# Kernel tuning notes

Measured on AMD Instinct MI355X. Metric: run time of the kernel, lower is better.

Reference implementation:

```python
"""Hybrid decoder layer: parallel RG-LRU branch and DSA-indexed sparse attention branch, merged by per-channel sigmoid gates (Griffin-style), followed by a causal ConvFFN; DeepNorm post-normalisation.

Inputs:  x (BATCH, SEQ, D_MODEL) float32, per-layer weights stacked on a leading DEPTH axis,
         one T5 relative-position bias table (REL_BUCKETS, N_HEADS) shared by all layers.
Output:  (BATCH, SEQ, D_MODEL).
"""
import math
import jax, jax.numpy as jnp
from jax import lax
import numpy as np

D_MODEL = 2048
BATCH = 8
SEQ = 2048
DEPTH = 1

D_RNN = D_MODEL
LRU_BLOCKS = 16
LRU_BLOCK = D_RNN // LRU_BLOCKS
LRU_CONV = 4
LRU_C = 8.0
N_HEADS = 16
HEAD_DIM = 128
IDX_HEADS = 16
IDX_DIM = 64
TOPK_MAX = 256
Q_BLOCK = 128
REL_BUCKETS = 32
REL_MAX_DIST = 128
D_FF = 3 * D_MODEL
FFN_CONV = 3
LN_EPS = 1e-5
ALPHA = (2.0 * DEPTH) ** 0.25
BETA = (8.0 * DEPTH) ** -0.25

SPLITS = (D_RNN, D_RNN, N_HEADS * HEAD_DIM, HEAD_DIM, HEAD_DIM,
          IDX_HEADS * IDX_DIM, IDX_DIM, IDX_HEADS, D_MODEL, D_MODEL)
D_IN = sum(SPLITS)
OFFSETS = tuple(int(v) for v in np.cumsum(SPLITS)[:-1])


def layer_norm(x, g, b):
    xf = x.astype(jnp.float32)
    mu = jnp.mean(xf, axis=-1, keepdims=True)
    var = jnp.mean(jnp.square(xf - mu), axis=-1, keepdims=True)
    y = (xf - mu) * lax.rsqrt(var + LN_EPS) * g.astype(jnp.float32) + b.astype(jnp.float32)
    return y.astype(x.dtype)


def causal_dwconv(x, w, b):
    width = w.shape[0]
    S = x.shape[1]
    xp = jnp.pad(x, ((0, 0), (width - 1, 0), (0, 0)))
    y = b + xp[:, 0:S] * w[0]
    for j in range(1, width):
        y = y + xp[:, j:j + S] * w[j]
    return y


def t5_bucket(rel):
    max_exact = REL_BUCKETS // 2
    nf = jnp.maximum(rel, 1).astype(jnp.float32)
    large = max_exact + (jnp.log(nf / max_exact) / math.log(REL_MAX_DIST / max_exact)
                         * (REL_BUCKETS - max_exact)).astype(jnp.int32)
    large = jnp.minimum(large, REL_BUCKETS - 1)
    return jnp.where(rel < max_exact, rel, large)


def rg_lru(x, gate_a_w, gate_a_b, gate_x_w, gate_x_b, lam):
    B, S, _ = x.shape
    xb = x.reshape(B, S, LRU_BLOCKS, LRU_BLOCK)
    r = jax.nn.sigmoid(jnp.einsum('bsnj,njk->bsnk', xb, gate_a_w).reshape(B, S, D_RNN) + gate_a_b)
    i = jax.nn.sigmoid(jnp.einsum('bsnj,njk->bsnk', xb, gate_x_w).reshape(B, S, D_RNN) + gate_x_b)
    log_a = -LRU_C * r.astype(jnp.float32) * jax.nn.softplus(-lam.astype(jnp.float32))
    a = jnp.exp(log_a)
    mult = jnp.sqrt(-jnp.expm1(2.0 * log_a))
    first = (jnp.arange(S) == 0)[None, :, None]
    mult = jnp.where(first, 1.0, mult)
    u = mult * (i * x).astype(jnp.float32)

    def combine(left, right):
        a1, b1 = left
        a2, b2 = right
        return a1 * a2, a2 * b1 + b2

    _, h = lax.associative_scan(combine, (a, u), axis=1)
    return h.astype(x.dtype)


def sparse_attention(q, k, v, qi, ki, wi, rel_bias, top_k):
    B, S, H, Dh = q.shape
    nb = S // Q_BLOCK
    qi32 = qi.astype(jnp.float32)
    ki32 = ki.astype(jnp.float32)
    wi32 = wi.astype(jnp.float32) * (IDX_HEADS ** -0.5)
    key_pos = jnp.arange(S)

    def to_blocks(t):
        return jnp.moveaxis(t.reshape((B, nb, Q_BLOCK) + t.shape[2:]), 1, 0)

    q_blocks = to_blocks(q)
    qi_blocks = to_blocks(qi32)
    wi_blocks = to_blocks(wi32)
    t_blocks = jnp.arange(S, dtype=jnp.int32).reshape(nb, Q_BLOCK)
    gather = jax.vmap(lambda tb, ib: tb[ib])

    def block_fn(args):
        q_b, qi_b, w_b, t_b = args
        dots = jnp.einsum('bthd,bsd->bths', qi_b, ki32) * (IDX_DIM ** -0.5)
        score = jnp.einsum('bths,bth->bts', jax.nn.relu(dots), w_b)
        causal = key_pos[None, :] <= t_b[:, None]
        score = jnp.where(causal[None], score, -jnp.inf)
        _, idx = lax.top_k(score, top_k)
        valid = idx <= t_b[None, :, None]
        k_sel = gather(k, idx)
        v_sel = gather(v, idx)
        logits = jnp.einsum('bthd,btkd->bhtk', q_b, k_sel).astype(jnp.float32) * (Dh ** -0.5)
        rel = t_b[None, :, None] - idx
        bias = rel_bias[t5_bucket(rel)].astype(jnp.float32)
        logits = logits + jnp.transpose(bias, (0, 3, 1, 2))
        logits = jnp.where(valid[:, None], logits, -jnp.inf)
        p = jax.nn.softmax(logits, axis=-1).astype(v.dtype)
        return jnp.einsum('bhtk,btkd->bthd', p, v_sel)

    out = lax.map(block_fn, (q_blocks, qi_blocks, wi_blocks, t_blocks))
    return jnp.moveaxis(out, 0, 1).reshape(B, S, H * Dh)


def setup_inputs(seed: int = 0) -> dict:
    key = jax.random.key(seed)
    ks = jax.random.split(key, 24)

    def nrm(k, shape, scale):
        return jax.random.normal(k, shape, jnp.float32) * scale

    u = jax.random.uniform(ks[9], (DEPTH, D_RNN), jnp.float32, minval=0.9 ** 2, maxval=0.999 ** 2)
    lru_lambda = -jnp.log(jnp.expm1(-0.5 * jnp.log(u)))
    return {
        "x": nrm(ks[0], (BATCH, SEQ, D_MODEL), 1.0),
        "w_in": nrm(ks[1], (DEPTH, D_MODEL, D_IN), D_MODEL ** -0.5),
        "lru_conv_w": nrm(ks[2], (DEPTH, LRU_CONV, D_RNN), LRU_CONV ** -0.5),
        "lru_conv_b": nrm(ks[3], (DEPTH, D_RNN), 0.01),
        "lru_gate_a_w": nrm(ks[4], (DEPTH, LRU_BLOCKS, LRU_BLOCK, LRU_BLOCK), LRU_BLOCK ** -0.5),
        "lru_gate_a_b": nrm(ks[5], (DEPTH, D_RNN), 0.01),
        "lru_gate_x_w": nrm(ks[6], (DEPTH, LRU_BLOCKS, LRU_BLOCK, LRU_BLOCK), LRU_BLOCK ** -0.5),
        "lru_gate_x_b": nrm(ks[7], (DEPTH, D_RNN), 0.01),
        "lru_lambda": lru_lambda,
        "idx_knorm_g": 1.0 + nrm(ks[10], (DEPTH, IDX_DIM), 0.01),
        "idx_knorm_b": nrm(ks[11], (DEPTH, IDX_DIM), 0.01),
        "rel_bias": nrm(ks[12], (REL_BUCKETS, N_HEADS), 0.1),
        "w_proj_lru": nrm(ks[13], (DEPTH, D_RNN, D_MODEL), D_RNN ** -0.5),
        "w_proj_attn": nrm(ks[14], (DEPTH, N_HEADS * HEAD_DIM, D_MODEL), (N_HEADS * HEAD_DIM) ** -0.5),
        "w_out": nrm(ks[15], (DEPTH, D_MODEL, D_MODEL), D_MODEL ** -0.5 * BETA),
        "ln1_g": 1.0 + nrm(ks[16], (DEPTH, D_MODEL), 0.01),
        "ln1_b": nrm(ks[17], (DEPTH, D_MODEL), 0.01),
        "ffn_w_up": nrm(ks[18], (DEPTH, D_MODEL, 2 * D_FF), D_MODEL ** -0.5),
        "ffn_conv_w": nrm(ks[19], (DEPTH, FFN_CONV, 2 * D_FF), FFN_CONV ** -0.5),
        "ffn_conv_b": nrm(ks[20], (DEPTH, 2 * D_FF), 0.01),
        "ffn_w_down": nrm(ks[21], (DEPTH, D_FF, D_MODEL), D_FF ** -0.5 * BETA),
        "ln2_g": 1.0 + nrm(ks[22], (DEPTH, D_MODEL), 0.01),
        "ln2_b": nrm(ks[23], (DEPTH, D_MODEL), 0.01),
    }


def reference(x, w_in, lru_conv_w, lru_conv_b, lru_gate_a_w, lru_gate_a_b, lru_gate_x_w, lru_gate_x_b,
              lru_lambda, idx_knorm_g, idx_knorm_b, rel_bias, w_proj_lru, w_proj_attn, w_out,
              ln1_g, ln1_b, ffn_w_up, ffn_conv_w, ffn_conv_b, ffn_w_down, ln2_g, ln2_b):
    B, S, _ = x.shape
    top_k = min(TOPK_MAX, S // 4)
    h = x
    for l in range(DEPTH):
        proj = h @ w_in[l]
        lru_x, lru_g, q, k, v, qi, ki, wi, g_lru, g_att = jnp.split(proj, OFFSETS, axis=-1)
        lru_x = causal_dwconv(lru_x, lru_conv_w[l], lru_conv_b[l])
        y_lru = jax.nn.gelu(lru_g, approximate=True) * rg_lru(
            lru_x, lru_gate_a_w[l], lru_gate_a_b[l], lru_gate_x_w[l], lru_gate_x_b[l], lru_lambda[l])
        q = q.reshape(B, S, N_HEADS, HEAD_DIM)
        qi = qi.reshape(B, S, IDX_HEADS, IDX_DIM)
        ki = layer_norm(ki, idx_knorm_g[l], idx_knorm_b[l])
        y_att = sparse_attention(q, k, v, qi, ki, wi, rel_bias, top_k)
        merged = (jax.nn.sigmoid(g_lru) * (y_lru @ w_proj_lru[l])
                  + jax.nn.sigmoid(g_att) * (y_att @ w_proj_attn[l]))
        h = layer_norm(ALPHA * h + merged @ w_out[l], ln1_g[l], ln1_b[l])
        up = causal_dwconv(h @ ffn_w_up[l], ffn_conv_w[l], ffn_conv_b[l])
        up_g, up_v = jnp.split(up, 2, axis=-1)
        ffn = (jax.nn.gelu(up_g, approximate=True) * up_v) @ ffn_w_down[l]
        h = layer_norm(ALPHA * h + ffn, ln2_g[l], ln2_b[l])
    return h
```

## Files before the change

### kernel.hip

```cpp
#include <hip/hip_runtime.h>
#include <hip/hip_cooperative_groups.h>
#include <cstdio>
#include <cstdint>
namespace cg = cooperative_groups;
namespace pg8 {
#define PG8_LAS __attribute__((address_space(3)))
typedef unsigned short bf16_t;
typedef short bf16x8 __attribute__((ext_vector_type(8)));
typedef float f32x4 __attribute__((ext_vector_type(4)));
typedef unsigned u32x4 __attribute__((ext_vector_type(4)));
constexpr int BM = 256, BK = 64, HALF = 128, HTB = HALF * BK * 2  , STAGE_BYTES = 8 * HTB, NXCD = 8, WGM = 8;

__host__ __device__ __forceinline__ int lds_byte(int r, int c) { const int st = (r >> 4) * 2 + (c >> 5), rr = r & 15, cc = c & 31, ob = rr * 64 + cc * 2; return st * 1024 + (ob ^ (((ob >> 9) & 1) << 5)); }
__host__ __device__ __forceinline__ void stage_rc(int b, int& R, int& C) { const int st = b / 1024, sb = b % 1024, swz = sb ^ (((sb >> 9) & 1) << 5); R = (st >> 1) * 16 + swz / 64; C = (st & 1) * 32 + (swz % 64) / 2; }
__host__ __device__ __forceinline__ int perm32(int rho) { const int n = rho >> 4, i = rho & 15; return 8 * (i >> 2) + 4 * n + (i & 3); }

struct Unit { int pm, pn; };
struct Gemm { const bf16_t* A; const bf16_t* Bt; int M, N, K, lda; size_t aalt; };

struct StaticOrder {
    int nM, nN, nwg, G, c;
    __host__ __device__ void init(int M, int N, int G_, int c_) { nM = M / BM; nN = N / BM; nwg = nM * nN; G = G_; c = c_; }
    __host__ __device__ bool next(int i, Unit& u) const {
        const long L = (long)i * G + c; if (L >= nwg) return false;
// ... 251 lines not shown
        }
        if constexpr (ALIGN_EPI) { if (wr == 0) PG8_BAR; }
        if constexpr (!Epi::AFTER_DRAIN) { E(acc, cur, wr, wc, fr, fq); S.done(cur); }
        if (!has_next) break;
#pragma unroll
        for (int a = 0; a < 2; ++a)
#pragma unroll
            for (int b = 0; b < 2; ++b)
#pragma unroll
                for (int m = 0; m < 4; ++m)
#pragma unroll
                    for (int n = 0; n < 2; ++n) acc[a][b][m][n] = (f32x4){0.f, 0.f, 0.f, 0.f};
        cur = nxt; cA = nA; cB = nB; ++ui;
        if constexpr (ALIGN_EPI) { if (wr == 1) PG8_BAR; }
    }
    PG8_WAIT_V(0);
    if constexpr (!ALIGN_EPI) { if (wr == 0) PG8_BAR; }
    PG8_BAR;
    if constexpr (Epi::AFTER_DRAIN) { E.fused(acc, cur, wr, wc, fr, fq, lds, wid, lane); S.done(cur); }
#undef PG8_SA
#undef PG8_SB
#undef PG8_STAGE
#undef PG8_LDA
#undef PG8_LDB
#undef PG8_MMA
#undef PG8_WAIT_V
#undef PG8_WAIT_L
#undef PG8_BAR
#undef PG8_SCHED
}
}
#define LAS __attribute__((address_space(3)))
typedef unsigned short bf16;
typedef unsigned v4u __attribute__((ext_vector_type(4)));
typedef unsigned v2u __attribute__((ext_vector_type(2)));
typedef float f32x4 __attribute__((ext_vector_type(4)));
typedef float f32x16 __attribute__((ext_vector_type(16)));
typedef short bf16x8 __attribute__((ext_vector_type(8)));
typedef short v4i16_t __attribute__((ext_vector_type(4)));
constexpr int NB = 8, S_ = 2048, D_ = 2048, T_ = NB * S_;
constexpr int NP = 11776;
constexpr int NIN = 11600;
constexpr int C_LX = 0, C_LG = 2048, C_Q = 4096, C_K = 6144, C_V = 6272, C_QI = 6400, C_KI = 7424, C_WI = 7488, C_GL = 7680, C_GA = 9728;
constexpr int FF = 6144, FF2 = 12288;
constexpr float LN_EPS = 1e-5f;
constexpr float ALPHA = 1.189207115f;
constexpr size_t MiB = 1u << 20;
constexpr size_t WS_WINT = 0, WS_XB = 48 * MiB;
constexpr size_t WS_WLA = 0, WS_WOUT = 16 * MiB, WS_WUP = 24 * MiB, WS_WDN = 72 * MiB;
constexpr size_t WS_PROJ = 112 * MiB;
constexpr size_t WS_KIN = 480 * MiB;
constexpr size_t WS_H1B = 112 * MiB, WS_ACT = 176 * MiB, WS_HEAD = 368 * MiB, WS_TAIL = 400 * MiB;
constexpr size_t WS_CTL = 482 * MiB;
constexpr size_t WS_END = 483 * MiB;
constexpr int LDS_BYTES = 147456;

__device__ __forceinline__ float bf_lo(unsigned u) { return __uint_as_float(u << 16); }
__device__ __forceinline__ float bf_hi(unsigned u) { return __uint_as_float(u & 0xffff0000u); }
__device__ __forceinline__ float bf1(bf16 h) { return __uint_as_float(((unsigned)h) << 16); }
__device__ __forceinline__ unsigned f2bf(float f) { unsigned u = __float_as_uint(f); return (u + 0x7fffu + ((u >> 16) & 1u)) >> 16; }
__device__ __forceinline__ unsigned pk2(float lo, float hi) { return pg8::cvt_pk_bf16(lo, hi); }
__device__ __forceinline__ float sigmoidf_(float x) { return __builtin_amdgcn_rcpf(1.0f + __expf(-x)); }
__device__ __forceinline__ float gelu_t(float x) { const float e = __builtin_amdgcn_exp2f(-x * (2.3022082f + 0.10294324f * x * x)); return x * __builtin_amdgcn_rcpf(1.0f + e); }
__device__ __forceinline__ float wave_sum(float v) {
#pragma unroll
    for (int o = 1; o < 64; o <<= 1) v += __shfl_xor(v, o);
    return v;
}
#define XB_TMO      128
#define XB_XCNT(j)  (256  + 64 * (j))
#define XB_XSUB(j)  (1280 + 64 * (j))
#define XB_XGEN(j)  (2304 + 64 * (j))
#define XB_TOP      3328
#define XB_TOPGEN   3392
#define XCD_BAR_WORDS 3456
#define XB_SPIN_CAP (1u << 18)

__device__ __forceinline__ unsigned xb_ld(unsigned* p)              { return __hip_atomic_load(p, __ATOMIC_RELAXED, __HIP_MEMORY_SCOPE_AGENT); }
__device__ __forceinline__ unsigned xb_add(unsigned* p, unsigned v) { return __hip_atomic_fetch_add(p, v, __ATOMIC_RELAXED, __HIP_MEMORY_SCOPE_AGENT); }
__device__ __forceinline__ unsigned xb_xcc_id() { return (unsigned)__builtin_amdgcn_s_getreg((3 << 11) | 20) & 0xFu; }
#define XB_SPIN(cond, bar) do { unsigned _sp = 0; while (cond) { __builtin_amdgcn_s_sleep(1); \
    if ((++_sp & 255u) == 0u) { if (xb_ld(&(bar)[XB_TMO])) break; if (_sp > XB_SPIN_CAP) { atomicAdd(&(bar)[XB_TMO], 1u); break; } } } } while (0)

struct XcdBarrier {
    unsigned* bar; unsigned x;
    volatile LAS unsigned* st;
};

__device__ __forceinline__ XcdBarrier xcd_barrier_post(unsigned* bar, volatile LAS unsigned* st, int tid) {
    XcdBarrier b; b.bar = bar; b.x = xb_xcc_id(); b.st = st;
    if (tid == 0) (void)xb_add(&bar[XB_XCNT(b.x)], 1u);
    return b;
}
__device__ __forceinline__ void xcd_barrier_complete(unsigned* bar, unsigned x, unsigned& nloc, unsigned& nx) {
    const unsigned G = gridDim.x * gridDim.y * gridDim.z;
    unsigned sum, cnt, mine, sp = 0u;
    for (;;) {
        sum = 0u; cnt = 0u; mine = 0u;
#pragma unroll
        for (unsigned j = 0; j < 16; ++j) { const unsigned c = xb_ld(&bar[XB_XCNT(j)]); sum += c; cnt += (c > 0u) ? 1u : 0u; mine = (j == x) ? c : mine; }
        if (sum == G) break;
        __builtin_amdgcn_s_sleep(1);
        if ((++sp & 255u) == 0u) { if (xb_ld(&bar[XB_TMO])) break; if (sp > XB_SPIN_CAP) { atomicAdd(&bar[XB_TMO], 1u); break; } }
    }
    nloc = mine > 0u ? mine : 1u; nx = cnt > 0u ? cnt : 1u;
}

// ... 30 lines not shown
    float* out; unsigned char* ws;
};
template <class MapN>
__device__ __forceinline__ void transpose_item(const float* W, int N, bf16* WT, int ldk, int koff, LAS float* scr, int kb, int nb, int lane, MapN map) {
    const int k0 = 64 * kb, n0 = 32 * nb; const int c4 = lane & 7, nn = n0 + 4 * c4;
    f32x4 v[8];
#pragma unroll
    for (int i = 0; i < 8; ++i) { const int kk = 8 * i + (lane >> 3); v[i] = nn < N ? *(const f32x4*)(W + (size_t)(k0 + kk) * N + nn) : (f32x4){0.f, 0.f, 0.f, 0.f}; }
#pragma unroll
    for (int i = 0; i < 8; ++i) { const int kk = 8 * i + (lane >> 3); LAS float* d = scr + kk * 33 + 4 * c4; d[0] = v[i][0]; d[1] = v[i][1]; d[2] = v[i][2]; d[3] = v[i][3]; }
    asm volatile("s_waitcnt lgkmcnt(0)" ::: "memory");
    const int c = lane & 7;
#pragma unroll
    for (int j = 0; j < 4; ++j) { const int n = (lane >> 3) + 8 * j; const LAS float* s = scr + (8 * c) * 33 + n;
        v4u o; o.x = pk2(s[0 * 33], s[1 * 33]); o.y = pk2(s[2 * 33], s[3 * 33]); o.z = pk2(s[4 * 33], s[5 * 33]); o.w = pk2(s[6 * 33], s[7 * 33]);
        if (n0 + n < N) *(v4u*)(WT + (size_t)map(n0 + n) * ldk + koff + k0 + 8 * c) = o; }
    asm volatile("s_waitcnt lgkmcnt(0)" ::: "memory");
}
struct MapId { __device__ __forceinline__ int operator()(int n) const { return n; } };
struct MapPair { int sel; __device__ __forceinline__ int operator()(int n) const { return 512 * (n >> 8) + 256 * sel + (n & 255); } };
struct MapIn { __device__ __forceinline__ int operator()(int n) const { return n < 7504 ? n : n + 176; } };
struct MapUp { __device__ __forceinline__ int operator()(int n) const { const int v = n >= FF ? 1 : 0, j = n - v * FF; return 256 * (j >> 7) + 128 * v + (j & 127); } };

__device__ __forceinline__ void phase0(const P& p, LAS unsigned char* lds, int gw, int NGW, int lane, int wave) {
    LAS float* scr = (LAS float*)(lds + wave * 16384);
    bf16* winT = (bf16*)(p.ws + WS_WINT);
    constexpr int NBLK = (NIN + 31) / 32;
    for (int it = gw; it < 32 * NBLK; it += NGW) transpose_item(p.w_in, NIN, winT, D_, 0, scr, it / NBLK, it % NBLK, lane, MapIn());
    for (int i = gw * 64 + lane; i < 176 * D_ / 8; i += NGW * 64) *(v4u*)(winT + (size_t)7504 * D_ + (size_t)i * 8) = (v4u){0u, 0u, 0u, 0u};
    bf16* xb = (bf16*)(p.ws + WS_XB);
    {   const size_t NT = (size_t)NGW * 64, n8 = (size_t)T_ * D_ / 8;
        for (size_t i = (size_t)gw * 64 + lane; i < n8; i += 4 * NT) {
            f32x4 a[4], b[4];
#pragma unroll
            for (int q = 0; q < 4; ++q) { const size_t j = i + q * NT; if (j < n8) { a[q] = *(const f32x4*)(p.x + j * 8); b[q] = *(const f32x4*)(p.x + j * 8 + 4); } }
#pragma unroll
            for (int q = 0; q < 4; ++q) { const size_t j = i + q * NT; if (j < n8) { v4u o; o.x = pk2(a[q][0], a[q][1]); o.y = pk2(a[q][2], a[q][3]); o.z = pk2(b[q][0], b[q][1]); o.w = pk2(b[q][2], b[q][3]); *(v4u*)(xb + j * 8) = o; } }
        } }
}
__device__ __forceinline__ void phase15(const P& p, LAS unsigned char* lds, int gw, int NGW, int lane, int wave) {
    LAS float* scr = (LAS float*)(lds + wave * 16384);
    bf16* wla = (bf16*)(p.ws + WS_WLA); bf16* wout = (bf16*)(p.ws + WS_WOUT); bf16* wup = (bf16*)(p.ws + WS_WUP); bf16* wdn = (bf16*)(p.ws + WS_WDN);
    constexpr int I_SQ = 32 * 64, I_UP = 32 * (FF2 / 32), I_DN = (FF / 64) * 64;
    constexpr int NIT = 3 * I_SQ + I_UP + I_DN;
    for (int it = gw; it < NIT; it += NGW) {
        int r = it;
        if (r < I_SQ) { transpose_item(p.w_pl, D_, wla, D_, 0, scr, r / 64, r % 64, lane, MapPair{0}); continue; } r -= I_SQ;
        if (r < I_SQ) { transpose_item(p.w_pa, D_, wla, D_, 0, scr, r / 64, r % 64, lane, MapPair{1}); continue; } r -= I_SQ;
        if (r < I_SQ) { transpose_item(p.w_out, D_, wout, D_, 0, scr, r / 64, r % 64, lane, MapId()); continue; } r -= I_SQ;
        if (r < I_UP) { transpose_item(p.w_up, FF2, wup, D_, 0, scr, r / (FF2 / 32), r % (FF2 / 32), lane, MapUp()); continue; } r -= I_UP;
        transpose_item(p.w_dn, D_, wdn, FF, 0, scr, r / 64, r % 64, lane, MapId());
    }
    const bf16* proj = (const bf16*)(p.ws + WS_PROJ); bf16* kin = (bf16*)(p.ws + WS_KIN);
    const float g = p.kn_g[lane], bta = p.kn_b[lane];
    for (int t = gw; t < T_; t += NGW) {
        const float v = bf1(proj[(size_t)t * NP + C_KI + lane]);
        const float mu = wave_sum(v) * (1.f / 64.f); const float d = v - mu; const float var = wave_sum(d * d) * (1.f / 64.f);
        kin[(size_t)t * 64 + lane] = (bf16)f2bf(d * __builtin_amdgcn_rsqf(var + LN_EPS) * g + bta);
    }
}
__device__ __forceinline__ void ln_rows(float* io, bf16* ob, const float* gam, const float* bet, int gw, int NGW, int lane) {
    for (int t = gw; t < T_; t += NGW) {
        f32x4* r = (f32x4*)(io + (size_t)t * D_) + lane; f32x4 v[8]; float s = 0.f;
#pragma unroll
        for (int j = 0; j < 8; ++j) { v[j] = r[64 * j]; s += (v[j][0] + v[j][1]) + (v[j][2] + v[j][3]); }
        const float mu = wave_sum(s) * (1.f / D_); float q = 0.f;
#pragma unroll
        for (int j = 0; j < 8; ++j) { v[j] = v[j] - mu; q += (v[j][0] * v[j][0] + v[j][1] * v[j][1]) + (v[j][2] * v[j][2] + v[j][3] * v[j][3]); }
        const float rstd = 1.0f / sqrtf(wave_sum(q) * (1.f / D_) + LN_EPS);
#pragma unroll
        for (int j = 0; j < 8; ++j) { const f32x4 g = *((const f32x4*)gam + lane + 64 * j), b = *((const f32x4*)bet + lane + 64 * j); const f32x4 o = v[j] * rstd * g + b; r[64 * j] = o;
            if (ob) { v2u w; w.x = pk2(o[0], o[1]); w.y = pk2(o[2], o[3]); *(v2u*)(ob + (size_t)t * D_ + 4 * (lane + 64 * j)) = w; } }
    }
}
__device__ __forceinline__ void ffn_fixup(const P& p, int gtid, int NT) {
    const float* head = (const float*)(p.ws + WS_HEAD); const float* tail = (const float*)(p.ws + WS_TAIL); bf16* act = (bf16*)(p.ws + WS_ACT);
    for (int i = gtid; i < (T_ / 64) * 2 * FF; i += NT) {
        const int j = i % FF, gr = i / FF, r = gr & 1, G = gr >> 1; const int tc = 256 * (j >> 7) + (j & 127);
        const bool first = (G & 31) == 0;
        float o2[2];
#pragma unroll
        for (int v = 0; v < 2; ++v) { const int c = tc + 128 * v, ch = j + v * FF;
            const float h0 = head[((size_t)G * 2 + 0) * FF2 + c], h1 = head[((size_t)G * 2 + 1) * FF2 + c];
            const float t0 = first ? 0.f : tail[((size_t)(G - 1) * 2 + 0) * FF2 + c], t1 = first ? 0.f : tail[((size_t)(G - 1) * 2 + 1) * FF2 + c];
            const float x0 = r ? h1 : h0, x1 = r ? h0 : t1, x2 = r ? t1 : t0;
            o2[v] = p.fc_b[ch] + p.fc_w[ch] * x2 + p.fc_w[FF2 + ch] * x1 + p.fc_w[2 * FF2 + ch] * x0; }
        act[(size_t)(G * 64 + r) * FF + j] = (bf16)f2bf(gelu_t(o2[0]) * o2[1]);
    }
}
template <bool STORE>
__device__ __forceinline__ void lru_unit(const P& p, LAS unsigned char* lds, int u, int tid, int lane, int wave) {
    constexpr int XA_P = 272;
    constexpr int GT_P = 132;
    LAS unsigned char* XA = lds;
    LAS float* XC = (LAS float*)(lds + 34816);
    LAS float* GT = (LAS float*)(lds + 67584);
    LAS float* SEGA = (LAS float*)(lds + 135168);
    LAS float* SEGH = SEGA + 512;
    LAS float* CAR = SEGH + 512;
    const int b = u >> 5, n = (u & 31) >> 1, half = u & 1, cin0 = 128 * n, cout0 = cin0 + 64 * half;
    bf16* proj = (bf16*)(p.ws + WS_PROJ);
    const int fr = lane & 15, fq = lane >> 4;
    bf16x8 Bf[4];
    { const float* Wg = (wave < 4 ? p.ga_w : p.gx_w) + (size_t)n * 128 * 128 + 64 * half + 16 * (wave & 3) + fr;
#pragma unroll
      for (int s = 0; s < 4; ++s) { unsigned w[4];
#pragma unroll
          for (int jj = 0; jj < 4; ++jj) w[jj] = pk2(Wg[(size_t)(32 * s + 8 * fq + 2 * jj) * 128], Wg[(size_t)(32 * s + 8 * fq + 2 * jj + 1) * 128]);
// ... 20 lines not shown
                v4u raw = (v4u){0u, 0u, 0u, 0u};
                if (t >= 0) raw = *(const v4u*)(proj + (size_t)(b * S_ + t) * NP + C_LX + cin0 + 8 * cg8);
#pragma unroll
                for (int k = 0; k < 4; ++k) { xr[r][2 * k] = bf_lo(raw[k]); xr[r][2 * k + 1] = bf_hi(raw[k]); } }
#pragma unroll
            for (int q = 0; q < 4; ++q) { float o[8];
#pragma unroll
                for (int e = 0; e < 8; ++e) o[e] = bb[e] + wj[0][e] * xr[q][e] + wj[1][e] * xr[q + 1][e] + wj[2][e] * xr[q + 2][e] + wj[3][e] * xr[q + 3][e];
                const int tok = 4 * tg + q;
                v4u w; w.x = pk2(o[0], o[1]); w.y = pk2(o[2], o[3]); w.z = pk2(o[4], o[5]); w.w = pk2(o[6], o[7]);
                *(LAS v4u*)(XA + tok * XA_P + cg8 * 16) = w;
                if ((cg8 >> 3) == half) { LAS float* xc = XC + tok * 64 + 8 * (cg8 & 7); *(LAS f32x4*)xc = (f32x4){o[0], o[1], o[2], o[3]}; *(LAS f32x4*)(xc + 4) = (f32x4){o[4], o[5], o[6], o[7]}; } }
        }
        bf16 lg[16];
#pragma unroll
        for (int k = 0; k < 16; ++k) lg[k] = proj[(size_t)(b * S_ + tc0 + 16 * seg + k) * NP + C_LG + cout0 + c];
        __syncthreads();
#pragma unroll
        for (int rt = 0; rt < 8; ++rt) { f32x4 acc = (f32x4){0.f, 0.f, 0.f, 0.f};
#pragma unroll
            for (int s = 0; s < 4; ++s) { const bf16x8 a = *(const LAS bf16x8*)(XA + (16 * rt + fr) * XA_P + (32 * s + 8 * fq) * 2); acc = __builtin_amdgcn_mfma_f32_16x16x32_bf16(a, Bf[s], acc, 0, 0, 0); }
#pragma unroll
            for (int i = 0; i < 4; ++i) GT[(16 * rt + 4 * fq + i) * GT_P + 16 * wave + fr] = acc[i]; }
        __syncthreads();
        float av[16], uv[16]; float hl = 0.f, Al = 1.f;
#pragma unroll
        for (int k = 0; k < 16; ++k) { const int tok = 16 * seg + k;
            const float r = sigmoidf_(GT[tok * GT_P + c] + ba), ii = sigmoidf_(GT[tok * GT_P + 64 + c] + bx);
            const float a = __expf(sp8 * r); float mult = sqrtf(fmaxf(1.0f - a * a, 0.f)); if (tc0 + tok == 0) mult = 1.0f;
            const float uu = mult * ii * XC[tok * 64 + c];
            av[k] = a; uv[k] = uu; hl = a * hl + uu; Al *= a; }
        SEGA[seg * 64 + c] = Al; SEGH[seg * 64 + c] = hl;
        __syncthreads();
        float cin = CAR[(ch & 1) * 64 + c];
        for (int s2 = 0; s2 < seg; ++s2) cin = SEGA[s2 * 64 + c] * cin + SEGH[s2 * 64 + c];
        if (seg == 7) CAR[((ch + 1) & 1) * 64 + c] = Al * cin + hl;
        float h = cin;
#pragma unroll
        for (int k = 0; k < 16; ++k) { h = av[k] * h + uv[k];
            const bf16 yv = (bf16)f2bf(gelu_t(bf1(lg[k])) * h); if (STORE || yv == 0x1234) proj[(size_t)(b * S_ + tc0 + 16 * seg + k) * NP + C_LG + cout0 + c] = yv; }
    }
    __syncthreads();
}
constexpr int A_VT = 0, VT_P = 288, A_LIST = 73728, A_BUCK = 81920, A_BIAS = 83968;
__device__ __forceinline__ unsigned offb(unsigned row, unsigned ch) { return 256u * row + 16u * (ch ^ (((row & 3) << 2) | ((row >> 2) & 3))); }
__device__ __forceinline__ void dsa_tables(const P& p, LAS unsigned char* lds, int tid) {
    LAS unsigned char* BUCK = lds + A_BUCK; LAS float* BIAS = (LAS float*)(lds + A_BIAS);
    for (int rel = tid; rel < S_; rel += 512) { int bk;
        if (rel < 16) bk = rel; else { const float nf = (float)rel; int lg = 16 + (int)(logf(nf / 16.0f) / 2.0794415416798357f * 16.0f); bk = lg < 31 ? lg : 31; }
        BUCK[rel] = (unsigned char)bk; }
    BIAS[tid] = p.rel_bias[tid];
    __syncthreads();
}
template <bool STORE>
__device__ __forceinline__ void dsa_unit(const P& p, LAS unsigned char* lds, int b, int tg, int lane, int wave) {
    bf16* proj = (bf16*)(p.ws + WS_PROJ); const bf16* kin = (const bf16*)(p.ws + WS_KIN);
    LAS unsigned short* LIST = (LAS unsigned short*)(lds + A_LIST) + wave * 512;
    LAS unsigned char* VT = lds + A_VT + wave * (32 * VT_P);
    const LAS unsigned char* BUCK = lds + A_BUCK; const LAS float* BIAS = (const LAS float*)(lds + A_BIAS);
    const int t0 = 16 * tg + 2 * wave;
    const size_t rowb = (size_t)b * S_;
    unsigned scr[64];
#ifdef DSA_NOIDX
#pragma unroll
    for (int j = 0; j < 64; ++j) scr[j] = lane * j;
#else
    {
        const int r = lane & 31, kh = lane >> 5;
        const int atok = t0 + ((r >> 2) & 1), ahead = 4 * (r >> 3) + (r & 3);
        bf16x8 Aq[4];
        { const bf16* qp = proj + (rowb + atok) * NP + C_QI + ahead * 64 + 32 * kh;
#pragma unroll
          for (int s = 0; s < 4; ++s) Aq[s] = *(const bf16x8*)(qp + 8 * s); }
        float wv[16];
        { const bf16* wp = proj + (rowb + t0 + kh) * NP + C_WI; const v4u w0 = *(const v4u*)wp, w1 = *(const v4u*)(wp + 8);
#pragma unroll
          for (int k = 0; k < 4; ++k) { wv[2 * k] = bf_lo(w0[k]) * 0.03125f; wv[2 * k + 1] = bf_hi(w0[k]) * 0.03125f; wv[8 + 2 * k] = bf_lo(w1[k]) * 0.03125f; wv[9 + 2 * k] = bf_hi(w1[k]) * 0.03125f; } }
        const int mytok = t0 + kh;
        const int ngrp = (t0 + 1) / 256 + 1;
#pragma unroll
        for (int g8 = 0; g8 < 8; ++g8) {
            if (g8 < ngrp) {
                bf16x8 kb[2][4];
                int l2 = lane; asm volatile("" : "+v"(l2));
                const bf16* kp = kin + (rowb + 32 * (g8 * 8) + (l2 & 31)) * 64 + 32 * (l2 >> 5);
                asm volatile("" : "+v"(kp));
#pragma unroll
                for (int s = 0; s < 4; ++s) kb[0][s] = *(const bf16x8*)(kp + 8 * s);
#pragma unroll
                for (int j = 0; j < 8; ++j) { const int blk = g8 * 8 + j, key = 32 * blk + r;
                    if (j < 7) { kp += 32 * 64; asm volatile("" : "+v"(kp));
#pragma unroll
                        for (int s = 0; s < 4; ++s) kb[(j + 1) & 1][s] = *(const bf16x8*)(kp + 8 * s); }
                    f32x16 acc;
#pragma unroll
                    for (int e = 0; e < 16; ++e) acc[e] = 0.f;
#pragma unroll
                    for (int s = 0; s < 4; ++s) acc = __builtin_amdgcn_mfma_f32_32x32x16_bf16(Aq[s], kb[j & 1][s], acc, 0, 0, 0);
                    float sc = 0.f;
#pragma unroll
                    for (int e = 0; e < 16; ++e) sc += wv[e] * fmaxf(acc[e], 0.f);
                    const unsigned ub = __float_as_uint(sc); const unsigned mono = ub ^ ((ub >> 31) ? 0xFFFFFFFFu : 0x80000000u);
                    unsigned sv = key <= mytok ? mono : 0u; asm volatile("" : "+v"(sv)); scr[blk] = sv;
                    __builtin_amdgcn_sched_barrier(0); }
            } else {
#pragma unroll
                for (int j = 0; j < 8; ++j) scr[g8 * 8 + j] = 0u;
            }
        }
    }
#endif
    {
        unsigned T = 0u;
        for (int bit = 31; bit >= 0; --bit) {
            const unsigned cand = T | (1u << bit); int clo = 0, chi = 0;
#pragma unroll
            for (int j = 0; j < 64; ++j) { const unsigned long long m = __ballot(scr[j] >= cand); clo += __popc((unsigned)m); chi += __popc((unsigned)(m >> 32)); }
            if ((lane < 32 ? clo : chi) >= 256) T = cand;
        }
        const unsigned Tm = T > 1u ? T : 1u;
        LAS unsigned short* mylist = LIST + (lane >> 5) * 256; int blo = 0, bhi = 0;
#pragma unroll
        for (int j = 0; j < 64; ++j) { const bool s = scr[j] >= Tm; const unsigned long long m = __ballot(s); const unsigned mlo = (unsigned)m, mhi = (unsigned)(m >> 32);
            const unsigned mm = lane < 32 ? mlo : mhi; const int pos = (lane < 32 ? blo : bhi) + __popc(mm & ((1u << (lane & 31)) - 1u));
            if (s && pos < 256) mylist[pos] = (unsigned short)(32 * j + (lane & 31));
            blo += __popc(mlo); bhi += __popc(mhi); }
        for (int q = (lane < 32 ? blo : bhi) + (lane & 31); q < 256; q += 32) mylist[q] = 0xFFFFu;
    }
    asm volatile("s_waitcnt lgkmcnt(0)" ::: "memory");
#ifndef DSA_NOATT
    int lane_a = lane; asm volatile("" : "+v"(lane_a));
    const int fr = lane_a & 15, fq = lane_a >> 4;
#pragma unroll 1
    for (int tt = 0; tt < 2; ++tt) {
        const int tok = t0 + tt; const LAS unsigned short* list = LIST + tt * 256;
        bf16x8 Qf[4];
        { const bf16* qp = proj + (rowb + tok) * NP + C_Q + fr * 128 + 32 * fq;
#pragma unroll
          for (int s = 0; s < 4; ++s) Qf[s] = *(const bf16x8*)(qp + 8 * s); }
        f32x4 sr[16];
#pragma unroll
        for (int gq = 0; gq < 4; ++gq) {
            bf16x8 kf[4][4];
#pragma unroll
            for (int g4 = 0; g4 < 4; ++g4) { const unsigned id = list[16 * (4 * gq + g4) + fr]; const unsigned key = id == 0xFFFFu ? 0u : id;
                const bf16* kp = proj + (rowb + key) * NP + C_K + 32 * fq;
#pragma unroll
                for (int s = 0; s < 4; ++s) kf[g4][s] = *(const bf16x8*)(kp + 8 * s); }
#pragma unroll
            for (int g4 = 0; g4 < 4; ++g4) {
#pragma unroll
                for (int s = 0; s < 4; ++s) asm volatile("" : "+v"(kf[g4][s]));
                f32x4 a = (f32x4){0.f, 0.f, 0.f, 0.f};
#pragma unroll
                for (int s = 0; s < 4; ++s) a = __builtin_amdgcn_mfma_f32_16x16x32_bf16(kf[g4][s], Qf[s], a, 0, 0, 0);
                asm volatile("" : "+v"(a)); sr[4 * gq + g4] = a; }
        }
        float mx = -INFINITY;
#ifndef DSA_NOSM
#pragma unroll
        for (int g = 0; g < 16; ++g) { const v2u i4 = *(const LAS v2u*)(list + 16 * g + 4 * fq);
#pragma unroll
            for (int i = 0; i < 4; ++i) { const unsigned id = (i & 1) ? (i4[i >> 1] >> 16) : (i4[i >> 1] & 0xffffu); const bool ok = id != 0xFFFFu;
                const int rel = ok ? tok - (int)id : 0; const int bk = BUCK[rel];
                const float lg = ok ? sr[g][i] * 0.08838834764831845f + BIAS[bk * 16 + fr] : -INFINITY; sr[g][i] = lg; mx = fmaxf(mx, lg); }
            if (g & 1) __builtin_amdgcn_sched_barrier(0); }
#endif
        mx = fmaxf(mx, __shfl_xor(mx, 16)); mx = fmaxf(mx, __shfl_xor(mx, 32));
        float sum = 0.f;
#pragma unroll
        for (int g = 0; g < 16; ++g)
#pragma unroll
            for (int i = 0; i < 4; ++i) { const float e = __expf(sr[g][i] - mx); sr[g][i] = e; sum += e; }
        sum += __shfl_xor(sum, 16); sum += __shfl_xor(sum, 32);
        const float inv = 1.0f / sum;
        v4u pbs[8];
#pragma unroll
        for (int c8 = 0; c8 < 8; ++c8) { pbs[c8].x = pk2(sr[2 * c8][0], sr[2 * c8][1]); pbs[c8].y = pk2(sr[2 * c8][2], sr[2 * c8][3]); pbs[c8].z = pk2(sr[2 * c8 + 1][0], sr[2 * c8 + 1][1]); pbs[c8].w = pk2(sr[2 * c8 + 1][2], sr[2 * c8 + 1][3]); asm volatile("" : "+v"(pbs[c8])); }
        f32x4 O[8];
#pragma unroll
        for (int c = 0; c < 8; ++c) O[c] = (f32x4){0.f, 0.f, 0.f, 0.f};
#ifndef DSA_NOPV
        LAS unsigned char* VTw = VT + fq * VT_P + fr * 16;
        LAS unsigned char* VTr = VT + (8 * fq + ((lane_a & 15) >> 2)) * VT_P + 8 * (lane_a & 3);
        v4u vreg[8];
#pragma unroll
        for (int i = 0; i < 8; ++i) { const int rho = 4 * i + fq;
            const unsigned id = list[16 * ((rho >> 2) & 1) + 4 * (rho >> 3) + (rho & 3)]; const unsigned key = id == 0xFFFFu ? 0u : id;
            vreg[i] = *(const v4u*)(proj + (rowb + key) * NP + C_V + 8 * fr); }
#pragma unroll
        for (int c8 = 0; c8 < 8; ++c8) {
            asm volatile("" ::: "memory");
#pragma unroll
            for (int i = 0; i < 8; ++i) { asm volatile("" : "+v"(vreg[i])); *(LAS v4u*)(VTw + i * (4 * VT_P)) = vreg[i]; }
            asm volatile("s_waitcnt lgkmcnt(0)" ::: "memory");
            if (c8 < 7) {
#pragma unroll
                for (int i = 0; i < 8; ++i) { const int rho = 4 * i + fq;
                    const unsigned id = list[16 * (2 * (c8 + 1) + ((rho >> 2) & 1)) + 4 * (rho >> 3) + (rho & 3)]; const unsigned key = id == 0xFFFFu ? 0u : id;
                    vreg[i] = *(const v4u*)(proj + (rowb + key) * NP + C_V + 8 * fr); }
            }
            const bf16x8 pb = __builtin_bit_cast(bf16x8, pbs[c8]);
#pragma unroll
            for (int c = 0; c < 8; ++c) {
                const v4i16_t x0 = __builtin_amdgcn_ds_read_tr16_b64_v4i16((LAS v4i16_t*)(VTr + 32 * c)), x1 = __builtin_amdgcn_ds_read_tr16_b64_v4i16((LAS v4i16_t*)(VTr + 4 * VT_P + 32 * c));
                bf16x8 va; va[0] = x0[0]; va[1] = x0[1]; va[2] = x0[2]; va[3] = x0[3]; va[4] = x1[0]; va[5] = x1[1]; va[6] = x1[2]; va[7] = x1[3];
                O[c] = __builtin_amdgcn_mfma_f32_16x16x32_bf16(va, pb, O[c], 0, 0, 0); if (c == 3) __builtin_amdgcn_sched_barrier(0); }
            asm volatile("s_waitcnt lgkmcnt(0)" ::: "memory");
        }
#endif
        bf16* op = proj + (rowb + tok) * NP + C_Q + fr * 128 + 4 * fq;
#pragma unroll
        for (int c = 0; c < 8; ++c) { v2u w; w.x = pk2(O[c][0] * inv, O[c][1] * inv); w.y = pk2(O[c][2] * inv, O[c][3] * inv); if (STORE || w.x == 0x12345678u) *(v2u*)(op + 16 * c) = w; }
    }
#endif
}
#ifndef PHM
#define PHM 0xFFFF
#endif
#ifndef ALIGN_P5
#define ALIGN_P5 true
#endif
#ifndef DUP_P5
#define DUP_P5 0
#endif
#ifndef DUP_P0
#define DUP_P0 0
#endif
#ifndef DUP_P15
#define DUP_P15 0
#endif
#ifndef DUP_P1
#define DUP_P1 0
#endif
#ifndef DUP_LRU
#define DUP_LRU 0
#endif
#ifndef DUP_DSA
#define DUP_DSA 0
#endif
#define GBAR() do { TIDS(); XcdBarrier b2_ = bar; asm volatile("" : "+s"(b2_.x)); xcd_barrier(b2_, tid); } while (0)
#define GEMM_PHASE_A(EpiT, g, E, AL) do { pg8::StaticOrder S_; S_.init((g).M, (g).N, G, (int)blockIdx.x); TIDS(); pg8::gemm_phase<EpiT, pg8::StaticOrder, AL, true>(lds, g, S_, E, tid); } while (0)
#define GEMM_PHASE(EpiT, g, E) GEMM_PHASE_A(EpiT, g, E, true)
__global__ void __launch_bounds__(512, 2) fwd_kernel(P p) {
    extern __shared__ __attribute__((aligned(16))) unsigned char lds_raw[];
    LAS unsigned char* lds = (LAS unsigned char*)lds_raw;
    cg::grid_group grid = cg::this_grid();
    const int G = gridDim.x, NGW = G * 8;
    const int wave_s = __builtin_amdgcn_readfirstlane((int)(threadIdx.x >> 6));
    if (threadIdx.x < 2) ((LAS unsigned*)(lds + LDS_BYTES - 256))[threadIdx.x] = 0u;
    XcdBarrier bar = xcd_barrier_post((unsigned*)(p.ws + WS_CTL), (volatile LAS unsigned*)(lds + LDS_BYTES - 256), (int)threadIdx.x);
#define TIDS() unsigned om_ = 0xFFFFFFFFu; asm volatile("" : "+s"(om_)); int tid = wave_s * 64 + (int)__builtin_amdgcn_mbcnt_hi(om_, __builtin_amdgcn_mbcnt_lo(om_, 0u)); const int lane = tid & 63, wave = wave_s, gw = blockIdx.x * 8 + wave; (void)gw; (void)lane
    bf16* proj = (bf16*)(p.ws + WS_PROJ);
#if PHM & 1
    { TIDS(); phase0(p, lds, gw, NGW, lane, wave); }
#if DUP_P0
    { TIDS(); phase0(p, lds, gw, NGW, lane, wave); }
#endif
#endif
    grid.sync();
#if PHM & 2
    { pg8::Gemm g{(const bf16*)(p.ws + WS_XB), (const bf16*)(p.ws + WS_WINT), T_, NP, D_, D_, 0}; pg8::EpiBf16<0> E{proj, NP, nullptr, 0, 0, 1.f}; GEMM_PHASE(pg8::EpiBf16<0>, g, E); }
#endif
    GBAR();
#if DUP_P1
    { pg8::Gemm g{(const bf16*)(p.ws + WS_XB), (const bf16*)(p.ws + WS_WINT), T_, NP, D_, D_, 0}; pg8::EpiBf16<0> E{proj, NP, nullptr, 0, 0, 1.f}; GEMM_PHASE(pg8::EpiBf16<0>, g, E); }
    GBAR();
#endif
#if PHM & 4
    { TIDS(); phase15(p, lds, gw, NGW, lane, wave); }
#if DUP_P15
    { TIDS(); phase15(p, lds, gw, NGW, lane, wave); }
#endif
#endif
    GBAR();
#if DUP_LRU
    { TIDS(); for (int u = blockIdx.x; u < 256; u += G) lru_unit<false>(p, lds, u, tid, lane, wave); }
#endif
#if DUP_DSA
    { TIDS(); dsa_tables(p, lds, tid);
    for (int w = blockIdx.x; w < 256; w += G) { const int b = w >> 5, j = w & 31;
#pragma unroll 1
        for (int q = 0; q < 4; ++q) { const int tg = q == 0 ? j : q == 1 ? 63 - j : q == 2 ? 64 + j : 127 - j; dsa_unit<false>(p, lds, b, tg, lane, wave); } } __syncthreads(); }
#endif
#if PHM & 8
    { TIDS(); for (int u = blockIdx.x; u < 256; u += G) lru_unit<true>(p, lds, u, tid, lane, wave); }
#endif
#if PHM & 16
    { TIDS(); dsa_tables(p, lds, tid);
    for (int w = blockIdx.x; w < 256; w += G) { const int b = w >> 5, j = w & 31;
#pragma unroll 1
        for (int q = 0; q < 4; ++q) { const int tg = q == 0 ? j : q == 1 ? 63 - j : q == 2 ? 64 + j : 127 - j; dsa_unit<true>(p, lds, b, tg, lane, wave); } } }
#endif
    GBAR();
#if PHM & 32
    { pg8::Gemm g{proj + C_LG, (const bf16*)(p.ws + WS_WLA), T_, 2 * D_, D_, NP, (size_t)D_ * 2}; pg8::EpiMerge E{proj, NP, C_GL, C_GA, p.out, D_, proj, NP};
      pg8::PairOrder S_; S_.init(T_, D_, G, (int)blockIdx.x); TIDS(); pg8::gemm_phase<pg8::EpiMerge, pg8::PairOrder, true, true>(lds, g, S_, E, tid); }
#endif
    GBAR();
#if PHM & 64
    { pg8::Gemm g{proj, (const bf16*)(p.ws + WS_WOUT), T_, D_, D_, NP, 0}; pg8::EpiResid E{p.x, p.out, D_, ALPHA}; GEMM_PHASE(pg8::EpiResid, g, E); }
#endif
    GBAR();
    { TIDS(); ln_rows(p.out, (bf16*)(p.ws + WS_H1B), p.ln1_g, p.ln1_b, gw, NGW, lane); }
    GBAR();
#if PHM & 128
    { pg8::Gemm g{(const bf16*)(p.ws + WS_H1B), (const bf16*)(p.ws + WS_WUP), T_, FF2, D_, D_, 0}; pg8::EpiGeglu E{(bf16*)(p.ws + WS_ACT), FF, p.fc_w, p.fc_b, (float*)(p.ws + WS_HEAD), (float*)(p.ws + WS_TAIL), FF}; GEMM_PHASE_A(pg8::EpiGeglu, g, E, ALIGN_P5); }
#if DUP_P5
    GBAR();
    { pg8::Gemm g{(const bf16*)(p.ws + WS_H1B), (const bf16*)(p.ws + WS_WUP), T_, FF2, D_, D_, 0}; pg8::EpiGeglu E{(bf16*)(p.ws + WS_ACT), FF, p.fc_w, p.fc_b, (float*)(p.ws + WS_HEAD), (float*)(p.ws + WS_TAIL), FF}; GEMM_PHASE_A(pg8::EpiGeglu, g, E, ALIGN_P5); }
#endif
#endif
    GBAR();
    { TIDS(); ffn_fixup(p, blockIdx.x * 512 + tid, G * 512); }
    GBAR();
#if PHM & 256
    { pg8::Gemm g{(const bf16*)(p.ws + WS_ACT), (const bf16*)(p.ws + WS_WDN), T_, D_, FF, FF, 0}; pg8::EpiResid E{p.out, p.out, D_, ALPHA}; GEMM_PHASE(pg8::EpiResid, g, E); }
#endif
    GBAR();
    { TIDS(); ln_rows(p.out, nullptr, p.ln2_g, p.ln2_b, gw, NGW, lane); }
}

extern "C" void kernel_launch(void* const* d_in, const int* in_sizes, int n_in, void* d_out, int out_size, void* d_ws, size_t ws_size, hipStream_t stream) {
    static int grid = 0;
    if (grid == 0) {
        if (n_in != 23 || out_size != T_ * D_ || ws_size < WS_END) { fprintf(stderr, "kernel_launch: unexpected shapes (n_in %d out %d ws %zu)\n", n_in, out_size, ws_size); grid = -1; return; }
        int dev = 0, cus = 0, per_cu = 0;
        (void)hipGetDevice(&dev); (void)hipDeviceGetAttribute(&cus, hipDeviceAttributeMultiprocessorCount, dev);
        (void)hipFuncSetAttribute((const void*)fwd_kernel, hipFuncAttributeMaxDynamicSharedMemorySize, LDS_BYTES);
        if (hipOccupancyMaxActiveBlocksPerMultiprocessor(&per_cu, (const void*)fwd_kernel, 512, LDS_BYTES) != hipSuccess || per_cu < 1) per_cu = 1;
        (void)hipGetLastError();
        grid = cus * per_cu;
    }
    if (grid < 0) return;
    (void)hipMemsetAsync((char*)d_ws + WS_CTL, 0, 16384, stream);
    P p{};
// ... 8 lines not shown
```

Before: 3.019 ms.

## Stage indexer keys in LDS, compact K/V copy, early-exit top-k radix search

Indexer keys for each 256-key group are now loaded cooperatively by the whole block into double-buffered LDS instead of each wave reading them from global memory. Phase 15 also copies K and V into a compact 256-element-per-token buffer so the sparse attention gathers stop striding over the wide projection rows. The top-k threshold search switches from ballot-and-popcount to DPP row reductions and exits early once both half-waves hit exactly 256 keys. The cost is extra block-wide syncs inside the DSA unit, which couple the waves, plus an extra workspace region and copy pass.

```diff
diff --git a/kernel.hip b/kernel.hip
--- a/kernel.hip
+++ b/kernel.hip
@@ -327,7 +327,8 @@
 constexpr size_t WS_KIN = 480 * MiB;
 constexpr size_t WS_H1B = 112 * MiB, WS_ACT = 176 * MiB, WS_HEAD = 368 * MiB, WS_TAIL = 400 * MiB;
 constexpr size_t WS_CTL = 482 * MiB;
-constexpr size_t WS_END = 483 * MiB;
+constexpr size_t WS_KV = 484 * MiB;
+constexpr size_t WS_END = 492 * MiB;
 constexpr int LDS_BYTES = 147456;
 
 __device__ __forceinline__ float bf_lo(unsigned u) { return __uint_as_float(u << 16); }
@@ -464,8 +465,10 @@
         transpose_item(p.w_dn, D_, wdn, FF, 0, scr, r / 64, r % 64, lane, MapId());
     }
     const bf16* proj = (const bf16*)(p.ws + WS_PROJ); bf16* kin = (bf16*)(p.ws + WS_KIN);
+    bf16* kv = (bf16*)(p.ws + WS_KV);
     const float g = p.kn_g[lane], bta = p.kn_b[lane];
     for (int t = gw; t < T_; t += NGW) {
+        if (lane < 32) *(v4u*)(kv + (size_t)t * 256 + 8 * lane) = *(const v4u*)(proj + (size_t)t * NP + C_K + 8 * lane);
         const float v = bf1(proj[(size_t)t * NP + C_KI + lane]);
         const float mu = wave_sum(v) * (1.f / 64.f); const float d = v - mu; const float var = wave_sum(d * d) * (1.f / 64.f);
         kin[(size_t)t * 64 + lane] = (bf16)f2bf(d * __builtin_amdgcn_rsqf(var + LN_EPS) * g + bta);
@@ -592,9 +595,9 @@
     BIAS[tid] = p.rel_bias[tid];
     __syncthreads();
 }
-template <bool STORE>
+template <bool STORE, bool ATT = true>
 __device__ __forceinline__ void dsa_unit(const P& p, LAS unsigned char* lds, int b, int tg, int lane, int wave) {
-    bf16* proj = (bf16*)(p.ws + WS_PROJ); const bf16* kin = (const bf16*)(p.ws + WS_KIN);
+    bf16* proj = (bf16*)(p.ws + WS_PROJ); const bf16* kin = (const bf16*)(p.ws + WS_KIN); const bf16* kv = (const bf16*)(p.ws + WS_KV);
     LAS unsigned short* LIST = (LAS unsigned short*)(lds + A_LIST) + wave * 512;
     LAS unsigned char* VT = lds + A_VT + wave * (32 * VT_P);
     const LAS unsigned char* BUCK = lds + A_BUCK; const LAS float* BIAS = (const LAS float*)(lds + A_BIAS);
@@ -618,31 +621,43 @@
           for (int k = 0; k < 4; ++k) { wv[2 * k] = bf_lo(w0[k]) * 0.03125f; wv[2 * k + 1] = bf_hi(w0[k]) * 0.03125f; wv[8 + 2 * k] = bf_lo(w1[k]) * 0.03125f; wv[9 + 2 * k] = bf_hi(w1[k]) * 0.03125f; } }
         const int mytok = t0 + kh;
         const int ngrp = (t0 + 1) / 256 + 1;
+        constexpr int KT_P = 144, KT_B = 256 * KT_P;
+        const int tid = wave * 64 + lane;
+        __syncthreads();
+        v4u kst[4];
+        { int t2 = tid; asm volatile("" : "+v"(t2)); const bf16* gp = kin + rowb * 64 + (size_t)t2 * 8;
+#pragma unroll
+          for (int i = 0; i < 4; ++i) kst[i] = *(const v4u*)(gp + i * 4096);
+#pragma unroll
+          for (int i = 0; i < 4; ++i) { const int id = tid + 512 * i; *(LAS v4u*)(lds + (id >> 3) * KT_P + (id & 7) * 16) = kst[i]; } }
+        __syncthreads();
 #pragma unroll
         for (int g8 = 0; g8 < 8; ++g8) {
             if (g8 < ngrp) {
-                bf16x8 kb[2][4];
-                int l2 = lane; asm volatile("" : "+v"(l2));
-                const bf16* kp = kin + (rowb + 32 * (g8 * 8) + (l2 & 31)) * 64 + 32 * (l2 >> 5);
-                asm volatile("" : "+v"(kp));
-#pragma unroll
-                for (int s = 0; s < 4; ++s) kb[0][s] = *(const bf16x8*)(kp + 8 * s);
+                const bool more = g8 + 1 < ngrp;
+                if (more) { int t2 = tid; asm volatile("" : "+v"(t2)); const bf16* gp = kin + (rowb + 256 * (g8 + 1)) * 64 + (size_t)t2 * 8;
+#pragma unroll
+                    for (int i = 0; i < 4; ++i) kst[i] = *(const v4u*)(gp + i * 4096); }
+                const LAS unsigned char* kt = lds + (g8 & 1) * KT_B + r * KT_P + 64 * kh;
 #pragma unroll
                 for (int j = 0; j < 8; ++j) { const int blk = g8 * 8 + j, key = 32 * blk + r;
-                    if (j < 7) { kp += 32 * 64; asm volatile("" : "+v"(kp));
-#pragma unroll
-                        for (int s = 0; s < 4; ++s) kb[(j + 1) & 1][s] = *(const bf16x8*)(kp + 8 * s); }
+                    bf16x8 kb[4];
+#pragma unroll
+                    for (int s = 0; s < 4; ++s) kb[s] = *(const LAS bf16x8*)(kt + j * (32 * KT_P) + 16 * s);
                     f32x16 acc;
 #pragma unroll
                     for (int e = 0; e < 16; ++e) acc[e] = 0.f;
 #pragma unroll
-                    for (int s = 0; s < 4; ++s) acc = __builtin_amdgcn_mfma_f32_32x32x16_bf16(Aq[s], kb[j & 1][s], acc, 0, 0, 0);
+                    for (int s = 0; s < 4; ++s) acc = __builtin_amdgcn_mfma_f32_32x32x16_bf16(Aq[s], kb[s], acc, 0, 0, 0);
                     float sc = 0.f;
 #pragma unroll
                     for (int e = 0; e < 16; ++e) sc += wv[e] * fmaxf(acc[e], 0.f);
                     const unsigned ub = __float_as_uint(sc); const unsigned mono = ub ^ ((ub >> 31) ? 0xFFFFFFFFu : 0x80000000u);
-                    unsigned sv = key <= mytok ? mono : 0u; asm volatile("" : "+v"(sv)); scr[blk] = sv;
-                    __builtin_amdgcn_sched_barrier(0); }
+                    unsigned sv = key <= mytok ? mono : 0u; asm volatile("" : "+v"(sv)); scr[blk] = sv; if (j & 1) __builtin_amdgcn_sched_barrier(0); }
+                if (more) {
+#pragma unroll
+                    for (int i = 0; i < 4; ++i) { const int id = tid + 512 * i; *(LAS v4u*)(lds + ((g8 + 1) & 1) * KT_B + (id >> 3) * KT_P + (id & 7) * 16) = kst[i]; } }
+                __syncthreads();
             } else {
 #pragma unroll
                 for (int j = 0; j < 8; ++j) scr[g8 * 8 + j] = 0u;
@@ -651,12 +666,19 @@
     }
 #endif
     {
-        unsigned T = 0u;
+        unsigned T = 0u; bool finlo = false, finhi = false;
         for (int bit = 31; bit >= 0; --bit) {
-            const unsigned cand = T | (1u << bit); int clo = 0, chi = 0;
-#pragma unroll
-            for (int j = 0; j < 64; ++j) { const unsigned long long m = __ballot(scr[j] >= cand); clo += __popc((unsigned)m); chi += __popc((unsigned)(m >> 32)); }
-            if ((lane < 32 ? clo : chi) >= 256) T = cand;
+            const unsigned cand = T | (1u << bit); int cnt = 0;
+#pragma unroll
+            for (int j = 0; j < 64; ++j) cnt += (scr[j] >= cand) ? 1 : 0;
+            cnt += __builtin_amdgcn_update_dpp(0, cnt, 0x111, 0xf, 0xf, true); cnt += __builtin_amdgcn_update_dpp(0, cnt, 0x112, 0xf, 0xf, true);
+            cnt += __builtin_amdgcn_update_dpp(0, cnt, 0x114, 0xf, 0xf, true); cnt += __builtin_amdgcn_update_dpp(0, cnt, 0x118, 0xf, 0xf, true);
+            cnt += __builtin_amdgcn_update_dpp(0, cnt, 0x142, 0xa, 0xf, false);
+            const int clo = __builtin_amdgcn_readlane(cnt, 31), chi = __builtin_amdgcn_readlane(cnt, 63);
+            const bool ulo = !finlo && clo >= 256, uhi = !finhi && chi >= 256;
+            if (lane < 32 ? ulo : uhi) T = cand;
+            finlo |= (clo == 256); finhi |= (chi == 256);
+            if (finlo && finhi) break;
         }
         const unsigned Tm = T > 1u ? T : 1u;
         LAS unsigned short* mylist = LIST + (lane >> 5) * 256; int blo = 0, bhi = 0;
@@ -668,7 +690,7 @@
         for (int q = (lane < 32 ? blo : bhi) + (lane & 31); q < 256; q += 32) mylist[q] = 0xFFFFu;
     }
     asm volatile("s_waitcnt lgkmcnt(0)" ::: "memory");
-#ifndef DSA_NOATT
+    if constexpr (ATT) {
     int lane_a = lane; asm volatile("" : "+v"(lane_a));
     const int fr = lane_a & 15, fq = lane_a >> 4;
 #pragma unroll 1
@@ -684,7 +706,7 @@
             bf16x8 kf[4][4];
 #pragma unroll
             for (int g4 = 0; g4 < 4; ++g4) { const unsigned id = list[16 * (4 * gq + g4) + fr]; const unsigned key = id == 0xFFFFu ? 0u : id;
-                const bf16* kp = proj + (rowb + key) * NP + C_K + 32 * fq;
+                const bf16* kp = kv + (rowb + key) * 256 + 32 * fq;
 #pragma unroll
                 for (int s = 0; s < 4; ++s) kf[g4][s] = *(const bf16x8*)(kp + 8 * s); }
 #pragma unroll
@@ -727,7 +749,7 @@
 #pragma unroll
         for (int i = 0; i < 8; ++i) { const int rho = 4 * i + fq;
             const unsigned id = list[16 * ((rho >> 2) & 1) + 4 * (rho >> 3) + (rho & 3)]; const unsigned key = id == 0xFFFFu ? 0u : id;
-            vreg[i] = *(const v4u*)(proj + (rowb + key) * NP + C_V + 8 * fr); }
+            vreg[i] = *(const v4u*)(kv + (rowb + key) * 256 + 128 + 8 * fr); }
 #pragma unroll
         for (int c8 = 0; c8 < 8; ++c8) {
             asm volatile("" ::: "memory");
@@ -738,7 +760,7 @@
 #pragma unroll
                 for (int i = 0; i < 8; ++i) { const int rho = 4 * i + fq;
                     const unsigned id = list[16 * (2 * (c8 + 1) + ((rho >> 2) & 1)) + 4 * (rho >> 3) + (rho & 3)]; const unsigned key = id == 0xFFFFu ? 0u : id;
-                    vreg[i] = *(const v4u*)(proj + (rowb + key) * NP + C_V + 8 * fr); }
+                    vreg[i] = *(const v4u*)(kv + (rowb + key) * 256 + 128 + 8 * fr); }
             }
             const bf16x8 pb = __builtin_bit_cast(bf16x8, pbs[c8]);
 #pragma unroll
@@ -753,7 +775,7 @@
 #pragma unroll
         for (int c = 0; c < 8; ++c) { v2u w; w.x = pk2(O[c][0] * inv, O[c][1] * inv); w.y = pk2(O[c][2] * inv, O[c][3] * inv); if (STORE || w.x == 0x12345678u) *(v2u*)(op + 16 * c) = w; }
     }
-#endif
+    }
 }
 #ifndef PHM
 #define PHM 0xFFFF
@@ -769,6 +791,9 @@
 #endif
 #ifndef DUP_P15
 #define DUP_P15 0
+#endif
+#ifndef DUP_DSA_ATT
+#define DUP_DSA_ATT true
 #endif
 #ifndef DUP_P1
 #define DUP_P1 0
@@ -821,7 +846,7 @@
     { TIDS(); dsa_tables(p, lds, tid);
     for (int w = blockIdx.x; w < 256; w += G) { const int b = w >> 5, j = w & 31;
 #pragma unroll 1
-        for (int q = 0; q < 4; ++q) { const int tg = q == 0 ? j : q == 1 ? 63 - j : q == 2 ? 64 + j : 127 - j; dsa_unit<false>(p, lds, b, tg, lane, wave); } } __syncthreads(); }
+        for (int q = 0; q < 4; ++q) { const int tg = q == 0 ? j : q == 1 ? 63 - j : q == 2 ? 64 + j : 127 - j; dsa_unit<false, DUP_DSA_ATT>(p, lds, b, tg, lane, wave); } } __syncthreads(); }
 #endif
 #if PHM & 8
     { TIDS(); for (int u = blockIdx.x; u < 256; u += G) lru_unit<true>(p, lds, u, tid, lane, wave); }
```

After: 2.923 ms. 3.2% less time.
